# Optimization experiments

Hardware: AMD Instinct MI355X
Metric: run time of the kernel (lower is better)

The kernel has to match this reference:

```python
import math
import jax, jax.numpy as jnp
from jax import lax

D_MODEL = 2048
BATCH = 1
SEQ = 8192
DEPTH = 4

W_SSM = 1024
SSM_GROUP = 16
SSM_GROUPS = W_SSM // SSM_GROUP
SSM_STATE = 64
SSM_STEP_MIN = 1e-3
SSM_STEP_MAX = 1e-1
W_RET = 1024
RET_HEADS = 8
RET_HEAD_DIM = W_RET // RET_HEADS
RET_CHUNK = 128
ROPE_BASE = 10000.0
W_RWKV = 1024
RWKV_HEAD_DIM = 64
RWKV_HEADS = W_RWKV // RWKV_HEAD_DIM
RWKV_DECAY_RANK = 64
RWKV_A_RANK = 64
RWKV_GATE_RANK = 128
RWKV_LO = RWKV_DECAY_RANK + RWKV_A_RANK + RWKV_GATE_RANK
RWKV_IN = 3 * W_RWKV + RWKV_LO
N_BRANCH = 3
D_FF = 5632
CONV_WIDTH = 3
OFF_SSM = 0
OFF_RET = OFF_SSM + W_SSM
OFF_RWKV = OFF_RET + 4 * W_RET
OFF_GATE = OFF_RWKV + RWKV_IN
N_IN = OFF_GATE + N_BRANCH * D_MODEL
DEEPNORM_ALPHA = (2.0 * DEPTH) ** 0.25
DEEPNORM_BETA = (8.0 * DEPTH) ** -0.25
LN_EPS = 1e-5
GN_EPS = 1e-5
RWKV_GN_EPS = 64e-5


def layer_norm(x, g, b):
    xf = x.astype(jnp.float32)
    mu = xf.mean(-1, keepdims=True)
    var = jnp.mean(jnp.square(xf - mu), -1, keepdims=True)
    return ((xf - mu) * lax.rsqrt(var + LN_EPS) * g + b).astype(x.dtype)


def head_norm(y, g, b, n_heads, eps):
    bsz, t, w = y.shape
    yh = y.astype(jnp.float32).reshape(bsz, t, n_heads, w // n_heads)
    mu = yh.mean(-1, keepdims=True)
    var = jnp.mean(jnp.square(yh - mu), -1, keepdims=True)
    return ((yh - mu) * lax.rsqrt(var + eps)).reshape(bsz, t, w) * g + b


def shift_right(z):
    return jnp.pad(z[:, :-1], ((0, 0), (1, 0), (0, 0)))


def causal_dwconv(h, w):
    kw = w.shape[0]
    t = h.shape[1]
    hp = jnp.pad(h, ((0, 0), (kw - 1, 0), (0, 0)))
    out = hp[:, 0:t] * w[0]
    for j in range(1, kw):
        out = out + hp[:, j:j + t] * w[j]
    return out


def rotary(x, positions):
    half = x.shape[-1] // 2
    inv_freq = ROPE_BASE ** (-jnp.arange(half, dtype=jnp.float32) / half)
    ang = positions.astype(jnp.float32)[..., None] * inv_freq
    cos = jnp.cos(ang)[:, :, None, :]
    sin = jnp.sin(ang)[:, :, None, :]
    x1, x2 = x[..., :half], x[..., half:]
    return jnp.concatenate([x1 * cos - x2 * sin, x2 * cos + x1 * sin], axis=-1)


def s5_branch(u, lam_re, lam_im, log_step, b_re, b_im, c_re, c_im, d_skip, w_glu):
    bsz, t, _ = u.shape
    uf = u.astype(jnp.float32)
    ug = uf.reshape(bsz, t, SSM_GROUPS, SSM_GROUP)
    step = jnp.exp(log_step.astype(jnp.float32))[:, None]
    lr = lam_re.astype(jnp.float32)
    li = lam_im.astype(jnp.float32)
    mag = jnp.exp(lr * step)
    ab_re = mag * jnp.cos(li * step)
    ab_im = mag * jnp.sin(li * step)
    denom = lr * lr + li * li
    f_re = ((ab_re - 1.0) * lr + ab_im * li) / denom
    f_im = (ab_im * lr - (ab_re - 1.0) * li) / denom
    bb_re = f_re[..., None] * b_re - f_im[..., None] * b_im
    bb_im = f_re[..., None] * b_im + f_im[..., None] * b_re
    bu_re = jnp.einsum('btgc,gpc->btgp', ug, bb_re)
    bu_im = jnp.einsum('btgc,gpc->btgp', ug, bb_im)
    a_re = jnp.broadcast_to(ab_re, bu_re.shape)
    a_im = jnp.broadcast_to(ab_im, bu_re.shape)

    def combine(e1, e2):
        a1r, a1i, b1r, b1i = e1
        a2r, a2i, b2r, b2i = e2
        return (a2r * a1r - a2i * a1i,
                a2r * a1i + a2i * a1r,
                a2r * b1r - a2i * b1i + b2r,
                a2r * b1i + a2i * b1r + b2i)

    _, _, s_re, s_im = lax.associative_scan(combine, (a_re, a_im, bu_re, bu_im), axis=1)
    y = (jnp.einsum('btgp,gcp->btgc', s_re, c_re)
         - jnp.einsum('btgp,gcp->btgc', s_im, c_im))
    y = y.reshape(bsz, t, W_SSM) + d_skip * uf
    z = jax.nn.gelu(y).astype(u.dtype)
    h = z @ w_glu
    return h[..., :D_MODEL] * jax.nn.sigmoid(h[..., D_MODEL:])


def retention_branch(q, k, v, g, positions, norm_g, norm_b, w_out):
    bsz, t, _ = q.shape
    c = RET_CHUNK
    n = t // c

    def heads(z):
        return z.astype(jnp.float32).reshape(bsz, t, RET_HEADS, RET_HEAD_DIM)

    qh = rotary(heads(q), positions)
    kh = rotary(heads(k), positions) * (RET_HEAD_DIM ** -0.5)
    vh = heads(v)
    qh = qh.reshape(bsz, n, c, RET_HEADS, RET_HEAD_DIM)
    kh = kh.reshape(bsz, n, c, RET_HEADS, RET_HEAD_DIM)
    vh = vh.reshape(bsz, n, c, RET_HEADS, RET_HEAD_DIM)
    log_gamma = jnp.log1p(-jnp.exp2(-5.0 - jnp.arange(RET_HEADS, dtype=jnp.float32)))
    idx = jnp.arange(c, dtype=jnp.float32)
    rel = idx[:, None] - idx[None, :]
    decay = jnp.where(rel >= 0, jnp.exp(log_gamma[:, None, None] * jnp.maximum(rel, 0.0)), 0.0)
    scores = jnp.einsum('bnihd,bnjhd->bnhij', qh, kh) * decay
    inner = jnp.einsum('bnhij,bnjhe->bnihe', scores, vh)
    k_decay = jnp.exp(log_gamma[None, :] * (c - 1.0 - idx)[:, None])
    kv = jnp.einsum('bnjhd,jh,bnjhe->nbhde', kh, k_decay, vh)
    chunk_decay = jnp.exp(log_gamma * c)[None, :, None, None]

    def step(state, kv_n):
        return chunk_decay * state + kv_n, state

    init = jnp.zeros((bsz, RET_HEADS, RET_HEAD_DIM, RET_HEAD_DIM), jnp.float32)
    _, prev = lax.scan(step, init, kv)
    q_decay = jnp.exp(log_gamma[None, :] * (idx + 1.0)[:, None])
    cross = jnp.einsum('bnihd,nbhde->bnihe', qh, prev) * q_decay[:, :, None]
    o = (inner + cross).reshape(bsz, t, W_RET)
    o = head_norm(o, norm_g, norm_b, RET_HEADS, GN_EPS)
    o = jax.nn.silu(g.astype(jnp.float32)) * o
    return o.astype(q.dtype) @ w_out


def rwkv7_branch(z, mu, w0, w2, a0, a2, g2, k_k, k_a, r_k, norm_g, norm_b, w_out):
    bsz, t, _ = z.shape
    zf = z.astype(jnp.float32)
    zs = zf + mu * (shift_right(zf) - zf)
    r = zs[..., 0:W_RWKV]
    k = zs[..., W_RWKV:2 * W_RWKV]
    v = zs[..., 2 * W_RWKV:3 * W_RWKV]
    o0 = 3 * W_RWKV
    w_lo = zs[..., o0:o0 + RWKV_DECAY_RANK]
    a_lo = zs[..., o0 + RWKV_DECAY_RANK:o0 + RWKV_DECAY_RANK + RWKV_A_RANK]
    g_lo = zs[..., o0 + RWKV_DECAY_RANK + RWKV_A_RANK:RWKV_IN]
    w = -jax.nn.softplus(-(w0 + jnp.tanh(w_lo) @ w2)) - 0.5
    decay = jnp.exp(-jnp.exp(w))
    a = jax.nn.sigmoid(a0 + a_lo @ a2)
    g = jax.nn.sigmoid(g_lo) @ g2

    def heads(y):
        return y.reshape(bsz, t, RWKV_HEADS, RWKV_HEAD_DIM)

    kk = heads(k * k_k)
    kk = kk / jnp.maximum(jnp.sqrt(jnp.sum(kk * kk, -1, keepdims=True)), 1e-12)
    k = k * (1.0 + (a - 1.0) * k_a)
    rh, kh, vh, ah, wh = heads(r), heads(k), heads(v), heads(a), heads(decay)

    def tmajor(y):
        return jnp.moveaxis(y, 1, 0)

    def step(S, inp):
        r_t, w_t, k_t, v_t, kk_t, a_t = inp
        sa = jnp.einsum('bhvk,bhk->bhv', S, -kk_t)
        S = (S * w_t[:, :, None, :] + sa[..., None] * (kk_t * a_t)[:, :, None, :]
             + v_t[..., None] * k_t[:, :, None, :])
        return S, jnp.einsum('bhvk,bhk->bhv', S, r_t)

    init = jnp.zeros((bsz, RWKV_HEADS, RWKV_HEAD_DIM, RWKV_HEAD_DIM), jnp.float32)
    xs = (tmajor(rh), tmajor(wh), tmajor(kh), tmajor(vh), tmajor(kk), tmajor(ah))
    _, y = lax.scan(step, init, xs)
    y = jnp.moveaxis(y, 0, 1).reshape(bsz, t, W_RWKV)
    y = head_norm(y, norm_g, norm_b, RWKV_HEADS, RWKV_GN_EPS)
    bonus = jnp.sum(rh * kh * r_k.reshape(RWKV_HEADS, RWKV_HEAD_DIM), -1, keepdims=True) * vh
    o = (y + bonus.reshape(bsz, t, W_RWKV)) * g
    return o.astype(z.dtype) @ w_out


def conv_ffn(x, w_up, w_conv, w_down):
    h = causal_dwconv(x @ w_up, w_conv)
    return (jax.nn.silu(h[..., :D_FF]) * h[..., D_FF:]) @ w_down


def setup_inputs(seed: int = 0) -> dict:
    key = jax.random.key(seed)
    ks = jax.random.split(key, 40)
    f32 = jnp.float32
    L = DEPTH

    def nrm(k, shape, scale):
        return jax.random.normal(k, shape, f32) * scale

    def unif(k, shape, lo, hi):
        return jax.random.uniform(k, shape, f32, lo, hi)

    inp = {}
    inp["x"] = nrm(ks[0], (BATCH, SEQ, D_MODEL), 1.0)
    inp["positions"] = jnp.broadcast_to(jnp.arange(SEQ, dtype=jnp.int32), (BATCH, SEQ))
    inp["w_in"] = nrm(ks[1], (L, D_MODEL, N_IN), D_MODEL ** -0.5)
    inp["ssm_lambda_re"] = -0.5 + nrm(ks[2], (L, SSM_GROUPS, SSM_STATE), 0.01)
    inp["ssm_lambda_im"] = (math.pi * jnp.arange(SSM_STATE, dtype=f32)
                            + nrm(ks[3], (L, SSM_GROUPS, SSM_STATE), 0.01))
    inp["ssm_log_step"] = unif(ks[4], (L, SSM_GROUPS), math.log(SSM_STEP_MIN), math.log(SSM_STEP_MAX))
    inp["ssm_b_re"] = nrm(ks[5], (L, SSM_GROUPS, SSM_STATE, SSM_GROUP), (2.0 * SSM_GROUP) ** -0.5)
    inp["ssm_b_im"] = nrm(ks[6], (L, SSM_GROUPS, SSM_STATE, SSM_GROUP), (2.0 * SSM_GROUP) ** -0.5)
    inp["ssm_c_re"] = nrm(ks[7], (L, SSM_GROUPS, SSM_GROUP, SSM_STATE), (2.0 / SSM_STATE) ** 0.5)
    inp["ssm_c_im"] = nrm(ks[8], (L, SSM_GROUPS, SSM_GROUP, SSM_STATE), (2.0 / SSM_STATE) ** 0.5)
    inp["ssm_d"] = nrm(ks[9], (L, W_SSM), 1.0)
    inp["ssm_glu"] = nrm(ks[10], (L, W_SSM, 2 * D_MODEL), W_SSM ** -0.5)
    inp["ret_norm_g"] = 1.0 + nrm(ks[11], (L, W_RET), 0.02)
    inp["ret_norm_b"] = nrm(ks[12], (L, W_RET), 0.02)
    inp["ret_out"] = nrm(ks[13], (L, W_RET, D_MODEL), W_RET ** -0.5)
    inp["rwkv_mu"] = unif(ks[14], (L, RWKV_IN), 0.0, 1.0)
    inp["rwkv_w0"] = unif(ks[15], (L, W_RWKV), -6.0, -1.0)
    inp["rwkv_w2"] = nrm(ks[16], (L, RWKV_DECAY_RANK, W_RWKV), 0.1 * RWKV_DECAY_RANK ** -0.5)
    inp["rwkv_a0"] = nrm(ks[17], (L, W_RWKV), 0.1)
# ... rest of the reference not shown
```

## Files before the change

kernel.hip:

```cpp
#include <hip/hip_runtime.h>
#include <cstdio>
#include <cstdint>

#define GAS __attribute__((address_space(1)))
#define LAS __attribute__((address_space(3)))
#ifndef RESID_LO
#define RESID_LO 1
#endif
typedef unsigned short bf16;
typedef short bf16x8 __attribute__((ext_vector_type(8)));
typedef float f32x4 __attribute__((ext_vector_type(4)));
typedef float f32x2 __attribute__((ext_vector_type(2)));
typedef unsigned u32x4 __attribute__((ext_vector_type(4)));
typedef unsigned u32x2 __attribute__((ext_vector_type(2)));

constexpr int T = 8192, D = 2048, DEPTH = 4;
constexpr int NIN = 14592, OFF_RET = 1024, OFF_RWKV = 5120, OFF_GATE = 8448;
constexpr int RWKV_IN = 3328, DFF = 5632;
constexpr float DN_ALPHA = 1.6817928305074290f;
constexpr float LN_EPS = 1e-5f, GN_EPS = 1e-5f, RWKV_GN_EPS = 64e-5f;

__device__ __forceinline__ float bf_lo(unsigned u) { return __uint_as_float(u << 16); }
__device__ __forceinline__ float bf_hi(unsigned u) { return __uint_as_float(u & 0xffff0000u); }
__device__ __forceinline__ float bf2f(bf16 b) { return __uint_as_float(((unsigned)b) << 16); }
typedef __bf16 bf16x2v __attribute__((ext_vector_type(2)));
__device__ __forceinline__ unsigned cvt_pk_bf16(float lo, float hi) { return __builtin_bit_cast(unsigned, __builtin_convertvector((f32x2){lo, hi}, bf16x2v)); }
__device__ __forceinline__ bf16 f2bf(float f) { return (bf16)(cvt_pk_bf16(f, 0.f) & 0xffffu); }
__device__ __forceinline__ u32x4 pack8(const f32x4 a, const f32x4 b) { u32x4 w; w.x = cvt_pk_bf16(a[0], a[1]); w.y = cvt_pk_bf16(a[2], a[3]); w.z = cvt_pk_bf16(b[0], b[1]); w.w = cvt_pk_bf16(b[2], b[3]); return w; }
__device__ __forceinline__ void unpack8(const u32x4 w, f32x4& a, f32x4& b) { a = (f32x4){bf_lo(w.x), bf_hi(w.x), bf_lo(w.y), bf_hi(w.y)}; b = (f32x4){bf_lo(w.z), bf_hi(w.z), bf_lo(w.w), bf_hi(w.w)}; }
__device__ __forceinline__ float sigm(float x) { return __builtin_amdgcn_rcpf(1.f + __expf(-x)); }
__device__ __forceinline__ f32x4 sigm4(f32x4 x) { return (f32x4){sigm(x[0]), sigm(x[1]), sigm(x[2]), sigm(x[3])}; }
__device__ __forceinline__ float gelu_tanh(float y) { const float z = 1.5957691216057308f * (y + 0.044715f * y * y * y); return y * sigm(z); }
__device__ __forceinline__ float ex2(float x) { return __builtin_amdgcn_exp2f(x); }
__device__ __forceinline__ float l2gamma(int h) {
    return h == 0 ? -0.04580368961312479f : h == 1 ? -0.02272007650008353f : h == 2 ? -0.011315313227834146f : h == 3 ? -0.005646563141142063f
         : h == 4 ? -0.0028205190623786626f : h == 5 ? -0.0014095702546713536f : h == 6 ? -0.0007046129765893727f : -0.0003522634716290214f;
}
__device__ __forceinline__ void sincos_cw(float x, float& sn, float& cs) {
    const float n = rintf(x * 0.6366197723675814f);
    float r = fmaf(-n, 1.570796251296997f, x); r = fmaf(-n, 7.549790126404332e-08f, r);
    const float r2 = r * r;
    const float sp = r + r * r2 * (-1.6666654611e-1f + r2 * (8.3321608736e-3f + r2 * (-1.9515295891e-4f)));
    const float cp = 1.f - 0.5f * r2 + r2 * r2 * (4.166664568298827e-2f + r2 * (-1.388731625493765e-3f + r2 * 2.443315711809948e-5f));
    const int q = (int)n & 3;
    sn = (q == 0) ? sp : (q == 1) ? cp : (q == 2) ? -sp : -cp;
    cs = (q == 0) ? cp : (q == 1) ? -sp : (q == 2) ? -cp : sp;
}
__device__ __forceinline__ float rsq(float x) { return __builtin_amdgcn_rsqf(x); }
__device__ __forceinline__ float softplus_f(float x) { return fmaxf(x, 0.f) + __logf(1.f + __expf(-fabsf(x))); }

namespace pg8 {
constexpr int BM = 256, BK = 64, HALF = 128, HTB = HALF * BK * 2, STAGE_BYTES = 8 * HTB, NXCD = 8, WGM = 8;
__host__ __device__ __forceinline__ int lds_byte(int r, int c) { const int st = (r >> 4) * 2 + (c >> 5), rr = r & 15, cc = c & 31, ob = rr * 64 + cc * 2; return st * 1024 + (ob ^ (((ob >> 9) & 1) << 5)); }
__host__ __device__ __forceinline__ void stage_rc(int b, int& R, int& C) { const int st = b / 1024, sb = b % 1024, swz = sb ^ (((sb >> 9) & 1) << 5); R = (st >> 1) * 16 + swz / 64; C = (st & 1) * 32 + (swz % 64) / 2; }
__host__ __device__ __forceinline__ int perm32(int rho) { const int n = rho >> 4, i = rho & 15; return 8 * (i >> 2) + 4 * n + (i & 3); }

struct Unit { int pm, pn, kind; };
struct Gemm { const GAS bf16* A; const GAS bf16* Bt; int lda, ldb, K; int mstep = 256; const GAS bf16* A2 = nullptr; const GAS bf16* Bt2 = nullptr; };

struct StaticOrder {
// ... 548 lines not shown
struct ProjOrder : pg8::StaticOrder {
    __device__ bool next(int i, Unit& u) const { if (!pg8::StaticOrder::next(i, u)) return false; if (u.pn >= 12) u.pn += 4; return true; }
};
struct GroupOrder {
    int G, c;
    __device__ bool next(int i, Unit& u) const { const int L = i * G + c; if (L >= 128) return false; u.pm = L; u.pn = L >> 1; u.kind = 0; return true; }
};
template <class S0, class S1> struct DualOrder {
    S0 a; S1 b; int n0, G, c;
    __device__ bool next(int i, Unit& u) const { const int L = i * G + c; if (L < n0) return a.next(L, u); if (!b.next(L - n0, u)) return false; u.kind = 1; return true; }
};

#ifndef PROBE_ID
#define PROBE_ID (-1)
#define PROBE_N 1
#endif
#define PRB(id) _Pragma("nounroll") for (int r_ = 0; r_ < ((id) == PROBE_ID ? PROBE_N : 1); ++r_)
__device__ __forceinline__ float wave_sum(float v) {
#pragma unroll
    for (int o = 1; o < 64; o <<= 1) v += __shfl_xor(v, o);
    return v;
}
#define LDS_WAIT() asm volatile("s_waitcnt lgkmcnt(0)" ::: "memory")

#ifndef DEFER_CONV
#define DEFER_CONV 1
#endif
#ifndef CONV_B1
#define CONV_B1 9500
#define CONV_B2 19000
#define CONV_B3 27000
#endif
__device__ __forceinline__ int dst_row(int mode, int n) {
    if (mode == 1) { if (n < 1024 || n >= 3072) return n; const int nl = n & 255, hh = nl >> 7, d = nl & 127; return (n - nl) + hh * 64 + (d & 63) + (d >> 6) * 128; }
    if (mode >= 2) { const int hn = (mode == 2) ? 2048 : 5632; return n < hn ? ((n >> 7) * 256 + (n & 127)) : (((n - hn) >> 7) * 256 + 128 + ((n - hn) & 127)); }
    return n;
}
constexpr int CONV_E0 = 32 * 456, CONV_E1 = CONV_E0 + 16 * 128, CONV_E2 = CONV_E1 + 16 * 64, CONV_E3 = CONV_E2 + 16 * 64, CONV_E4 = CONV_E3 + 32 * 64, CONV_E5 = CONV_E4 + 32 * 352, CONV_TOT = CONV_E5 + 88 * 64;
struct ConvItem { int m, K, N, kb, nb; };
__device__ __forceinline__ ConvItem conv_decode(int it) { ConvItem d; int r;
    if (it < CONV_E0) { d.m = 0; d.K = 2048; d.N = NIN; r = it; d.kb = r / 456; d.nb = r - d.kb * 456; }
    else if (it < CONV_E1) { d.m = 1; d.K = 1024; d.N = 4096; r = it - CONV_E0; d.kb = r >> 7; d.nb = r & 127; }
    else if (it < CONV_E2) { d.m = 2; d.K = 1024; d.N = 2048; r = it - CONV_E1; d.kb = r >> 6; d.nb = r & 63; }
    else if (it < CONV_E3) { d.m = 3; d.K = 1024; d.N = 2048; r = it - CONV_E2; d.kb = r >> 6; d.nb = r & 63; }
    else if (it < CONV_E4) { d.m = 4; d.K = 2048; d.N = 2048; r = it - CONV_E3; d.kb = r >> 6; d.nb = r & 63; }
    else if (it < CONV_E5) { d.m = 5; d.K = 2048; d.N = 11264; r = it - CONV_E4; d.kb = r / 352; d.nb = r - d.kb * 352; }
    else { d.m = 6; d.K = 5632; d.N = 2048; r = it - CONV_E5; d.kb = r >> 6; d.nb = r & 63; }
    return d;
}
__device__ __forceinline__ const GAS float* conv_src(const Ctx& c, int l, const ConvItem& d) {
    const int ii = d.m == 0 ? 2 : d.m == 1 ? 11 : d.m == 2 ? 14 : d.m == 3 ? 26 : d.m == 4 ? 27 : d.m == 5 ? 30 : 32;
    return inp(c, ii) + (size_t)l * ((size_t)d.K * d.N);
}
template <int DEP> __device__ __forceinline__ void conv_items(const Ctx& c0, int l, int b0, int b1, int wIdx, int nW) { const Ctx c = fresh(c0);
    LAS float* scr = (LAS float*)(c.lds + c.wave * 8704);
    LAS float* GB = (LAS float*)(c.lds + 8 * 8704);
    __syncthreads();
    { const int t4 = c.tid * 4; f32x4 gi = (f32x4){1.f, 1.f, 1.f, 1.f}, bi = (f32x4){0.f, 0.f, 0.f, 0.f};
      if (l > 0) { gi = *(const GAS f32x4*)(inp(c, 33) + (size_t)(l - 1) * D + t4); bi = *(const GAS f32x4*)(inp(c, 34) + (size_t)(l - 1) * D + t4); }
      const f32x4 gu = *(const GAS f32x4*)(inp(c, 28) + (size_t)l * D + t4), bu = *(const GAS f32x4*)(inp(c, 29) + (size_t)l * D + t4);
      *(LAS f32x4*)(GB + t4) = gi; *(LAS f32x4*)(GB + 2048 + t4) = bi; *(LAS f32x4*)(GB + 4096 + t4) = gu; *(LAS f32x4*)(GB + 6144 + t4) = bu; }
    __syncthreads();
    const int lane = c.lane, kr = lane >> 3, ns = lane & 7;
    int it = b0 + wIdx;
    if (it >= b1) return;
    const int last = b1 - 1;
    f32x4 q0[8], q1[8], q2[8], q3[8];
#define TR_LOAD(dst, item_) do { int item = (item_); item = item < last ? item : last; const ConvItem d_ = conv_decode(item); const GAS float* src_ = conv_src(c, l, d_) + (size_t)(64 * d_.kb + kr) * d_.N + 32 * d_.nb + 4 * ns; \
        _Pragma("unroll") for (int i = 0; i < 8; ++i) dst[i] = __builtin_nontemporal_load((const GAS f32x4*)(src_ + (size_t)(8 * i) * d_.N)); } while (0)
#define TR_PROC(src, item) do { \
        const ConvItem d = conv_decode(item); const int m = d.m, K = d.K, N = d.N, kb = d.kb, k0 = 64 * d.kb, n0 = 32 * d.nb; \
        const int mode = m == 0 ? 1 : m == 1 ? 2 : m == 5 ? 3 : 0; const bool fold = (m == 0) || (m == 5); \
        const size_t wsoff = m == 0 ? WS_WIN : m == 1 ? WS_WGLU : m == 2 ? WS_WRET : m == 3 ? WS_WRWKV : m == 4 ? WS_WO : m == 5 ? WS_WUP : WS_WDOWN; \
        GAS bf16* WT = (GAS bf16*)(wsp(c) + wsoff) + (size_t)l * ((size_t)K * N); \
        GAS float* P1 = (GAS float*)(wsp(c) + WS_PART) + (size_t)l * 64 * (NIN + 11264) + (m == 5 ? 64 * NIN : 0); GAS float* P2 = P1 + 32 * N;        \
        _Pragma("unroll") for (int i = 0; i < 8; ++i) { _Pragma("unroll") for (int e = 0; e < 4; ++e) scr[(8 * i + kr) * 33 + 4 * ns + e] = src[i][e]; } \
        LDS_WAIT(); asm volatile("" ::: "memory"); \
        const int cch = lane & 7; \
        f32x4 g0 = (f32x4){1.f, 1.f, 1.f, 1.f}, g1 = g0, b0v = (f32x4){0.f, 0.f, 0.f, 0.f}, b1v = b0v; \
        if (fold) { const LAS float* gb = GB + (m == 5 ? 4096 : 0) + k0 + 8 * cch; g0 = *(const LAS f32x4*)gb; g1 = *(const LAS f32x4*)(gb + 4); b0v = *(const LAS f32x4*)(gb + 2048); b1v = *(const LAS f32x4*)(gb + 2052); } \
        _Pragma("unroll") for (int j = 0; j < 4; ++j) { const int n = (lane >> 3) + 8 * j; const LAS float* sp = scr + (8 * cch) * 33 + n; \
            const f32x4 w0 = (f32x4){sp[0 * 33], sp[1 * 33], sp[2 * 33], sp[3 * 33]}, w1 = (f32x4){sp[4 * 33], sp[5 * 33], sp[6 * 33], sp[7 * 33]}; \
            const u32x4 o = pack8(w0 * g0, w1 * g1); const int dr = dst_row(mode, n0 + n); \
            __builtin_nontemporal_store(o, (GAS u32x4*)(WT + (size_t)dr * K + k0 + 8 * cch)); \
            if (fold) { f32x4 u0, u1; unpack8(o, u0, u1); const f32x4 e0 = w0 * b0v, e1 = w1 * b1v; \
                float p1 = ((u0[0] + u0[1]) + (u0[2] + u0[3])) + ((u1[0] + u1[1]) + (u1[2] + u1[3])), p2 = ((e0[0] + e0[1]) + (e0[2] + e0[3])) + ((e1[0] + e1[1]) + (e1[2] + e1[3])); \
                p1 += __shfl_xor(p1, 1); p1 += __shfl_xor(p1, 2); p1 += __shfl_xor(p1, 4); p2 += __shfl_xor(p2, 1); p2 += __shfl_xor(p2, 2); p2 += __shfl_xor(p2, 4); \
                if (cch == 0) { P1[(size_t)kb * N + dr] = p1; P2[(size_t)kb * N + dr] = p2; } } } \
        LDS_WAIT(); asm volatile("" ::: "memory"); } while (0)
    if constexpr (DEP == 3) {
        TR_LOAD(q0, it); TR_LOAD(q1, it + nW); TR_LOAD(q2, it + 2 * nW);
#pragma nounroll
        for (;;) {
            TR_LOAD(q3, it + 3 * nW); TR_PROC(q0, it); it += nW; if (it >= b1) break;
            TR_LOAD(q0, it + 3 * nW); TR_PROC(q1, it); it += nW; if (it >= b1) break;
            TR_LOAD(q1, it + 3 * nW); TR_PROC(q2, it); it += nW; if (it >= b1) break;
            TR_LOAD(q2, it + 3 * nW); TR_PROC(q3, it); it += nW; if (it >= b1) break;
        }
    } else {
        TR_LOAD(q0, it);
#pragma nounroll
        for (;;) {
            TR_LOAD(q1, it + nW); TR_PROC(q0, it); it += nW; if (it >= b1) break;
            TR_LOAD(q0, it + nW); TR_PROC(q1, it); it += nW; if (it >= b1) break;
        }
    }
#undef TR_LOAD
#undef TR_PROC
}
__device__ __forceinline__ void ssm_prep_item(const Ctx& c, int l, int g) {
    LAS float* APOW = (LAS float*)c.lds;
    LAS float* BB = APOW + 17 * 128;
    LAS float* CC = BB + 2048;
    LAS float* KT = CC + 2048;
    LAS float* FF = KT + 4096;
    const int lg = l * 64 + g, tid = c.tid;
    const GAS float* b_re = inp(c, 6) + (size_t)lg * 1024; const GAS float* b_im = inp(c, 7) + (size_t)lg * 1024;
    const GAS float* c_re = inp(c, 8) + (size_t)lg * 1024; const GAS float* c_im = inp(c, 9) + (size_t)lg * 1024;
    if (tid < 64) {
        const float step = __expf(inp(c, 5)[lg]), lr = inp(c, 3)[lg * 64 + tid], li = inp(c, 4)[lg * 64 + tid];
        const float x = lr * step, y = li * step;
        for (int d = 0; d <= 16; ++d) { const float mag = __expf(x * (float)d), ang = y * (float)d; float sn, cs; sincos_cw(ang, sn, cs); APOW[(d * 64 + tid) * 2] = mag * cs; APOW[(d * 64 + tid) * 2 + 1] = mag * sn; }
        float sy, cy, sh, chh; sincos_cw(y, sy, cy); sincos_cw(0.5f * y, sh, chh);
        const float em1 = (fabsf(x) < 0.1f) ? x * (1.f + x * (0.5f + x * (0.16666667f + x * (0.041666668f + x * (0.0083333338f + x * 0.0013888889f))))) : (__expf(x) - 1.f);
        const float re1 = em1 * cy - 2.f * sh * sh, im1 = (em1 + 1.f) * sy, den = lr * lr + li * li;
        FF[tid * 2] = (re1 * lr + im1 * li) / den; FF[tid * 2 + 1] = (im1 * lr - re1 * li) / den;
    }
    __syncthreads();
    for (int idx = tid; idx < 1024; idx += 512) { const int p = idx >> 4; const float br = b_re[idx], bi = b_im[idx], fr = FF[p * 2], fi = FF[p * 2 + 1];
        BB[idx * 2] = fr * br - fi * bi; BB[idx * 2 + 1] = fr * bi + fi * br; CC[idx * 2] = c_re[idx]; CC[idx * 2 + 1] = c_im[idx]; }
    __syncthreads();
    for (int e = tid; e < 4096; e += 512) { const int d = e >> 8, ch = (e >> 4) & 15, c2 = e & 15; float s = 0.f;
        for (int p = 0; p < 64; ++p) { const float ar = APOW[(d * 64 + p) * 2], ai = APOW[(d * 64 + p) * 2 + 1], br = BB[(p * 16 + c2) * 2], bi = BB[(p * 16 + c2) * 2 + 1];
            const float er = ar * br - ai * bi, ei = ar * bi + ai * br; s += CC[(ch * 64 + p) * 2] * er - CC[(ch * 64 + p) * 2 + 1] * ei; }
        KT[e] = s; }
    __syncthreads();
    GAS bf16* MST = (GAS bf16*)(wsp(c) + WS_MST) + (size_t)lg * 65536;
    for (int e = tid; e < 8192; e += 512) { const int r = e >> 5, k8 = e & 31, j = k8 >> 1, c2b = (k8 & 1) * 8; float v[8];
#pragma unroll
        for (int q = 0; q < 8; ++q) { v[q] = 0.f;
// ... 234 lines not shown
__device__ __forceinline__ void rw1_phase(const Ctx& c0, int l) { const Ctx c = fresh(c0);
    LAS bf16* sAt = (LAS bf16*)c.lds; LAS bf16* sBt = sAt + 64 * RP2; LAS bf16* sKt = sBt + 64 * RP2; LAS bf16* sRt = sKt + 64 * RP2; LAS bf16* sBtT = sRt + 64 * RP2; LAS bf16* sKtT = sBtT + 64 * RP2;
    LAS bf16* sVT = sKtT + 64 * RP2; LAS bf16* sAak = sVT + 64 * RP2; LAS bf16* sArb = sAak + 64 * RP2; LAS bf16* sArk = sArb + 64 * RP2; LAS bf16* sT = sArk + 64 * RP2; LAS bf16* sTT = sT + 64 * RP2;
    LAS bf16* sAab = sTT + 64 * RP2; LAS float* F = (LAS float*)(sAab + 64 * RP2); LAS float* SEG = F + 4096;
    LAS bf16* sUT = sKt; LAS bf16* sW1T = sAt; LAS bf16* sB2T = sBt;
#define RW1_BAR() do { asm volatile("s_waitcnt lgkmcnt(0)" ::: "memory"); __builtin_amdgcn_s_barrier(); asm volatile("" ::: "memory"); } while (0)
    float lw[8], av[8], prm[6]; bf16 zc[8][3], zp0[3];
#define RW1_FETCH(it2) do { const int h2 = (it2) >> 7, n2 = (it2) & 127, col2 = 64 * h2 + c.lane, t02 = 64 * n2 + 8 * c.wave; GAS unsigned char* ws2 = wsp(c); \
        { const GAS float* mu2 = inp(c, 15) + (size_t)l * RWKV_IN; prm[0] = mu2[col2]; prm[1] = mu2[1024 + col2]; prm[2] = mu2[2048 + col2]; prm[3] = (inp(c, 21) + l * 1024)[col2]; prm[4] = (inp(c, 22) + l * 1024)[col2]; prm[5] = (inp(c, 23) + l * 1024)[col2]; } \
        const GAS float* LW2 = (const GAS float*)(ws2 + WS_DEC); const GAS bf16* AA2 = (const GAS bf16*)(ws2 + WS_AA); const GAS bf16* zr2 = (const GAS bf16*)(ws2 + WS_ZR) + (size_t)t02 * RWKV_IN + col2; \
        _Pragma("unroll") for (int i = 0; i < 8; ++i) { const size_t g = (size_t)(t02 + i) * 1024 + col2; lw[i] = LW2[g]; av[i] = bf2f(AA2[g]); \
            _Pragma("unroll") for (int j = 0; j < 3; ++j) { zc[i][j] = zr2[(size_t)i * RWKV_IN + 1024 * j]; if (i == 0) zp0[j] = (t02 > 0) ? zr2[1024 * j - RWKV_IN] : (bf16)0; } } } while (0)
    if (c.bx < 2048) RW1_FETCH(c.bx);
    for (int it = c.bx; it < 2048; it += c.G) { const int h = it >> 7, n = it & 127; const size_t rec = (size_t)(h * 128 + n);
        int w_ = c.wave; asm volatile("" : "+s"(w_)); const int w = w_;
        int lane = c.lane; asm volatile("" : "+v"(lane)); const int tid = w * 64 + lane, l15 = lane & 15, q = lane >> 4;
        GAS unsigned char* ws = wsp(c);
        GAS bf16* BV = (GAS bf16*)(ws + WS_RW);
        PRB(410) { const int k = lane, seg = w, col = 64 * h + k; const int t0 = 64 * n + 8 * seg;
          const float mur = prm[0], muk = prm[1], muv = prm[2], kkc = prm[3], kac = prm[4], rkc = prm[5];
          float run = 0.f;
#pragma unroll
          for (int i = 0; i < 8; ++i) { run += lw[i]; F[(8 * seg + i) * 64 + k] = run; }
          SEG[seg * 64 + k] = run;
          RW1_BAR();
          float off = 0.f;
#pragma unroll
          for (int s2 = 0; s2 < 8; ++s2) off += (s2 < seg) ? SEG[s2 * 64 + k] : 0.f;
#pragma unroll
          for (int i = 0; i < 8; ++i) { const int l = 8 * seg + i; const float lp = F[l * 64 + k] + off, P = __expf(lp), Pm1 = __expf(lp - lw[i]), iP = __expf(-lp);
              float r = bf2f(zc[i][0]), kx = bf2f(zc[i][1]), v = bf2f(zc[i][2]);
              { const bf16 q0 = i ? zc[i > 0 ? i - 1 : 0][0] : zp0[0], q1 = i ? zc[i > 0 ? i - 1 : 0][1] : zp0[1], q2 = i ? zc[i > 0 ? i - 1 : 0][2] : zp0[2];
                r += mur * (bf2f(q0) - r); kx += muk * (bf2f(q1) - kx); v += muv * (bf2f(q2) - v); }
              const float a = av[i], kkr = kx * kkc, nrm = fmaxf(__builtin_amdgcn_sqrtf(wave_sum_dpp(kkr * kkr)), 1e-12f), kk = kkr * __builtin_amdgcn_rcpf(nrm);
              const float kp = kx * (1.f + (a - 1.f) * kac), bb = kk * a, bon = wave_sum_dpp(r * kp * rkc);
              BV[(size_t)(t0 + i) * 1024 + col] = f2bf(bon * v);
              const bf16 bt = f2bf(bb * iP), kt = f2bf(kp * iP);
              sAt[l * RP2 + k] = f2bf(-kk * Pm1); sBt[l * RP2 + k] = bt; sKt[l * RP2 + k] = kt; sRt[l * RP2 + k] = f2bf(r * P);
              sBtT[k * RP2 + l] = bt; sKtT[k * RP2 + l] = kt; sVT[k * RP2 + l] = f2bf(v);
              if (l == 63) ((GAS float*)(ws + WS_PL))[rec * 256 + k] = P; }
          if (it + c.G < 2048) RW1_FETCH(it + c.G);
          RW1_BAR(); }
        PRB(411) { const int p = w >> 1; const LAS bf16* pa = (p < 2) ? sAt : sRt; const LAS bf16* pb = (p & 1) ? sKt : sBt;
#pragma unroll
          for (int i8 = 0; i8 < 8; ++i8) { const int tt = (w & 1) * 8 + i8, mt = tt >> 2, nt = tt & 3;
              const f32x4 a = mm16((f32x4){0.f, 0.f, 0.f, 0.f}, pa + 16 * mt * RP2, pb + 16 * nt * RP2, lane);
#pragma unroll
              for (int r = 0; r < 4; ++r) { const int i = 16 * mt + 4 * q + r, j = 16 * nt + l15; const bool keep = (p < 2) ? (j < i) : (j <= i); const float x = keep ? a[r] : 0.f;
                  if (p == 0) { F[i * 64 + j] = x; sAab[i * RP2 + j] = f2bf(x); } else (p == 1 ? sAak : (p == 2 ? sArb : sArk))[i * RP2 + j] = f2bf(x); } }
          { const int f = tid >> 6, mt = f >> 1, s2 = f & 1; ((GAS u32x4*)(ws + WS_AF))[(rec * 8 + f) * 64 + lane] = frag_kperm(sAt + (16 * mt + l15) * RP2, s2, q); }
          { const int row = tid >> 3, c8 = tid & 7; *(GAS u32x4*)((GAS bf16*)(ws + WS_RT) + rec * 4096 + row * 64 + c8 * 8) = *(const LAS u32x4*)(sRt + row * RP2 + c8 * 8); }
          RW1_BAR(); }
        PRB(412) {
        if (w == 0) { const int hb = lane >> 5, cc = lane & 31; const LAS float* Fb = F + (32 * hb) * 64 + 32 * hb; float Tr[32]; f32x4 fr2[2][8];
            Tr[0] = fmaxf(0.f, 1.f - fabsf((float)cc)); sT[(32 * hb) * RP2 + 32 * hb + cc] = f2bf(Tr[0]);
            fr2[1][0] = *(const LAS f32x4*)(Fb + 64);
#pragma unroll
            for (int i = 1; i < 32; ++i) {
                if (i + 1 < 32) {
#pragma unroll
                    for (int j4 = 0; j4 < (i + 4) / 4; ++j4) fr2[(i + 1) & 1][j4] = *(const LAS f32x4*)(Fb + (i + 1) * 64 + 4 * j4); }
                float ac[4] = {fmaxf(0.f, 1.f - fabsf((float)cc - (float)i)), 0.f, 0.f, 0.f};
#pragma unroll
                for (int j4 = 0; j4 < (i + 3) / 4; ++j4) {
#pragma unroll
                    for (int e = 0; e < 4; ++e) if (4 * j4 + e < i) ac[e] += fr2[i & 1][j4][e] * Tr[4 * j4 + e]; }
                const float a = (ac[0] + ac[1]) + (ac[2] + ac[3]); Tr[i] = a; sT[(32 * hb + i) * RP2 + 32 * hb + cc] = f2bf(a); }
#pragma unroll
            for (int i8 = 0; i8 < 4; ++i8) { u32x4 o; o.x = cvt_pk_bf16(Tr[8 * i8], Tr[8 * i8 + 1]); o.y = cvt_pk_bf16(Tr[8 * i8 + 2], Tr[8 * i8 + 3]); o.z = cvt_pk_bf16(Tr[8 * i8 + 4], Tr[8 * i8 + 5]); o.w = cvt_pk_bf16(Tr[8 * i8 + 6], Tr[8 * i8 + 7]);
                *(LAS u32x4*)(sTT + (32 * hb + cc) * RP2 + 32 * hb + 8 * i8) = o; }
            unsigned zz = 0u; asm volatile("" : "+v"(zz)); const u32x4 z4 = (u32x4){zz, zz, zz, zz};
            *(LAS u32x4*)(sT + cc * RP2 + 32 + 16 * hb) = z4; *(LAS u32x4*)(sT + cc * RP2 + 32 + 16 * hb + 8) = z4;
            *(LAS u32x4*)(sTT + (32 + cc) * RP2 + 16 * hb) = z4; *(LAS u32x4*)(sTT + (32 + cc) * RP2 + 16 * hb + 8) = z4;
            asm volatile("s_waitcnt lgkmcnt(0)" ::: "memory");
            LAS bf16* sMT = (LAS bf16*)SEG;
#pragma unroll
            for (int t4 = 0; t4 < 4; ++t4) { const int mt2 = t4 >> 1, nt2 = t4 & 1;
                const bf16x8 a = *(const LAS bf16x8*)(sAab + (32 + 16 * mt2 + l15) * RP2 + 8 * q), b = *(const LAS bf16x8*)(sTT + (16 * nt2 + l15) * RP2 + 8 * q);
                const f32x4 m4 = __builtin_amdgcn_mfma_f32_16x16x32_bf16(a, b, (f32x4){0.f, 0.f, 0.f, 0.f}, 0, 0, 0);
                u32x2 o; o.x = cvt_pk_bf16(m4[0], m4[1]); o.y = cvt_pk_bf16(m4[2], m4[3]); *(LAS u32x2*)(sMT + (16 * nt2 + l15) * 32 + 16 * mt2 + 4 * q) = o; }
            asm volatile("s_waitcnt lgkmcnt(0)" ::: "memory");
#pragma unroll
            for (int t4 = 0; t4 < 4; ++t4) { const int mt2 = t4 >> 1, nt2 = t4 & 1;
                const bf16x8 a = *(const LAS bf16x8*)(sT + (32 + 16 * mt2 + l15) * RP2 + 32 + 8 * q), b = *(const LAS bf16x8*)(sMT + (16 * nt2 + l15) * 32 + 8 * q);
                const f32x4 t4v = __builtin_amdgcn_mfma_f32_16x16x32_bf16(a, b, (f32x4){0.f, 0.f, 0.f, 0.f}, 0, 0, 0);
#pragma unroll
                for (int r = 0; r < 4; ++r) sT[(32 + 16 * mt2 + 4 * q + r) * RP2 + 16 * nt2 + l15] = f2bf(t4v[r]);
                u32x2 o; o.x = cvt_pk_bf16(t4v[0], t4v[1]); o.y = cvt_pk_bf16(t4v[2], t4v[3]); *(LAS u32x2*)(sTT + (16 * nt2 + l15) * RP2 + 32 + 16 * mt2 + 4 * q) = o; }
        } else {
            for (int tt = w - 1; tt < 16; tt += 7) { const int mt = tt >> 2, vt = tt & 3;
                const f32x4 a = mm16((f32x4){0.f, 0.f, 0.f, 0.f}, sAak + 16 * mt * RP2, sVT + 16 * vt * RP2, lane);
                u32x2 o; o.x = cvt_pk_bf16(a[0], a[1]); o.y = cvt_pk_bf16(a[2], a[3]); *(LAS u32x2*)(sUT + (16 * vt + l15) * RP2 + 16 * mt + 4 * q) = o; }
        }
        RW1_BAR(); }
        PRB(413) {
        if (w < 4) { const int vt = w;
#pragma unroll
            for (int mt = 0; mt < 4; ++mt) { const f32x4 a = mm16((f32x4){0.f, 0.f, 0.f, 0.f}, sT + 16 * mt * RP2, sUT + 16 * vt * RP2, lane);
                u32x2 o; o.x = cvt_pk_bf16(a[0], a[1]); o.y = cvt_pk_bf16(a[2], a[3]); *(LAS u32x2*)(sW1T + (16 * vt + l15) * RP2 + 16 * mt + 4 * q) = o; }
            asm volatile("s_waitcnt lgkmcnt(0)" ::: "memory");
#pragma unroll
            for (int mt = 0; mt < 4; ++mt) {
                f32x4 a = mm16<true>((f32x4){0.f, 0.f, 0.f, 0.f}, sArb + 16 * mt * RP2, sW1T + 16 * vt * RP2, lane); a = mm16<true>(a, sArk + 16 * mt * RP2, sVT + 16 * vt * RP2, lane);
                GAS bf16* dst = (GAS bf16*)(ws + WS_Y0) + rec * 4096;
                { u32x2 o; o.x = cvt_pk_bf16(a[0], a[1]); o.y = cvt_pk_bf16(a[2], a[3]); *(GAS u32x2*)(dst + (16 * mt + l15) * 64 + 16 * vt + 4 * q) = o; }
                f32x4 b = mm16((f32x4){0.f, 0.f, 0.f, 0.f}, sBtT + 16 * mt * RP2, sW1T + 16 * vt * RP2, lane); b = mm16(b, sKtT + 16 * mt * RP2, sVT + 16 * vt * RP2, lane);
                { u32x2 o; o.x = cvt_pk_bf16(b[0], b[1]); o.y = cvt_pk_bf16(b[2], b[3]); ((GAS u32x2*)(ws + WS_VK2F))[(rec * 16 + mt * 4 + vt) * 64 + lane] = o; } }
        } else { const int j = w - 4;
#pragma unroll
            for (int lt = 0; lt < 4; ++lt) { const f32x4 a = mm16((f32x4){0.f, 0.f, 0.f, 0.f}, sBtT + 16 * j * RP2, sTT + 16 * lt * RP2, lane);
#pragma unroll
                for (int r = 0; r < 4; ++r) sB2T[(16 * j + 4 * q + r) * RP2 + 16 * lt + l15] = f2bf(a[r]); }
            asm volatile("s_waitcnt lgkmcnt(0)" ::: "memory");
#pragma unroll
            for (int s2 = 0; s2 < 2; ++s2) ((GAS u32x4*)(ws + WS_BF))[(rec * 8 + 2 * j + s2) * 64 + lane] = frag_kperm(sB2T + (16 * j + l15) * RP2, s2, q);
            GAS bf16* dst = (GAS bf16*)(ws + WS_ARBT) + rec * 4096;
#pragma unroll
            for (int nt = 0; nt < 4; ++nt) { const f32x4 a = mm16<true>((f32x4){0.f, 0.f, 0.f, 0.f}, sArb + 16 * j * RP2, sTT + 16 * nt * RP2, lane);
                u32x2 o; o.x = cvt_pk_bf16(a[0], a[1]); o.y = cvt_pk_bf16(a[2], a[3]); *(GAS u32x2*)(dst + (16 * j + l15) * 64 + 16 * nt + 4 * q) = o; }
        }
        RW1_BAR(); } }
}
#undef RW1_BAR
#undef RW1_FETCH
__device__ __forceinline__ void rw2_phase(const Ctx& c0) { const Ctx c = fresh(c0);
    GAS unsigned char* ws = wsp(c); const int h = c.bx, w = c.wave, lane = c.lane, l15 = lane & 15, q = lane >> 4;
// ... 292 lines not shown
```

Before: 6.790 ms.

## Block the RWKV triangular solve into 16-row diagonal blocks with MFMA off-diagonal updates

```diff
diff --git a/kernel.hip b/kernel.hip
--- a/kernel.hip
+++ b/kernel.hip
@@ -5,7 +5,7 @@
 #define GAS __attribute__((address_space(1)))
 #define LAS __attribute__((address_space(3)))
 #ifndef RESID_LO
-#define RESID_LO 1
+#define RESID_LO 0
 #endif
 typedef unsigned short bf16;
 typedef short bf16x8 __attribute__((ext_vector_type(8)));
@@ -660,6 +660,7 @@
     const int ii = d.m == 0 ? 2 : d.m == 1 ? 11 : d.m == 2 ? 14 : d.m == 3 ? 26 : d.m == 4 ? 27 : d.m == 5 ? 30 : 32;
     return inp(c, ii) + (size_t)l * ((size_t)d.K * d.N);
 }
+template <int CTRL> __device__ __forceinline__ float shl_dpp(float x) { return __builtin_bit_cast(float, __builtin_amdgcn_mov_dpp(__builtin_bit_cast(int, x), CTRL, 0xf, 0xf, true)); }
 template <int DEP> __device__ __forceinline__ void conv_items(const Ctx& c0, int l, int b0, int b1, int wIdx, int nW) { const Ctx c = fresh(c0);
     LAS float* scr = (LAS float*)(c.lds + c.wave * 8704);
     LAS float* GB = (LAS float*)(c.lds + 8 * 8704);
@@ -693,7 +694,7 @@
             __builtin_nontemporal_store(o, (GAS u32x4*)(WT + (size_t)dr * K + k0 + 8 * cch)); \
             if (fold) { f32x4 u0, u1; unpack8(o, u0, u1); const f32x4 e0 = w0 * b0v, e1 = w1 * b1v; \
                 float p1 = ((u0[0] + u0[1]) + (u0[2] + u0[3])) + ((u1[0] + u1[1]) + (u1[2] + u1[3])), p2 = ((e0[0] + e0[1]) + (e0[2] + e0[3])) + ((e1[0] + e1[1]) + (e1[2] + e1[3])); \
-                p1 += __shfl_xor(p1, 1); p1 += __shfl_xor(p1, 2); p1 += __shfl_xor(p1, 4); p2 += __shfl_xor(p2, 1); p2 += __shfl_xor(p2, 2); p2 += __shfl_xor(p2, 4); \
+                p1 += shl_dpp<0x101>(p1); p2 += shl_dpp<0x101>(p2); p1 += shl_dpp<0x102>(p1); p2 += shl_dpp<0x102>(p2); p1 += shl_dpp<0x104>(p1); p2 += shl_dpp<0x104>(p2);        \
                 if (cch == 0) { P1[(size_t)kb * N + dr] = p1; P2[(size_t)kb * N + dr] = p2; } } } \
         LDS_WAIT(); asm volatile("" ::: "memory"); } while (0)
     if constexpr (DEP == 3) {
@@ -1034,26 +1035,43 @@
           { const int row = tid >> 3, c8 = tid & 7; *(GAS u32x4*)((GAS bf16*)(ws + WS_RT) + rec * 4096 + row * 64 + c8 * 8) = *(const LAS u32x4*)(sRt + row * RP2 + c8 * 8); }
           RW1_BAR(); }
         PRB(412) {
-        if (w == 0) { const int hb = lane >> 5, cc = lane & 31; const LAS float* Fb = F + (32 * hb) * 64 + 32 * hb; float Tr[32]; f32x4 fr2[2][8];
-            Tr[0] = fmaxf(0.f, 1.f - fabsf((float)cc)); sT[(32 * hb) * RP2 + 32 * hb + cc] = f2bf(Tr[0]);
+        if (w == 0) { const int b4 = lane >> 4, cc = lane & 15; const LAS float* Fb = F + (16 * b4) * 64 + 16 * b4; f32x4 Tr4[4], fr2[2][4];
+            LAS bf16* sM1 = (LAS bf16*)SEG;
+            { unsigned zz = 0u; asm volatile("" : "+v"(zz)); const u32x4 z4 = (u32x4){zz, zz, zz, zz};
+#pragma unroll
+              for (int e = 0; e < 9; ++e) { *(LAS u32x4*)(sT + (lane + 64 * e) * 8) = z4; *(LAS u32x4*)(sTT + (lane + 64 * e) * 8) = z4; }
+              *(LAS u32x4*)(sM1 + lane * 8) = z4; *(LAS u32x4*)(sM1 + (lane + 64) * 8) = z4; }
+            { float zf = 0.f; asm volatile("" : "+v"(zf));
+#pragma unroll
+              for (int j4 = 0; j4 < 4; ++j4) Tr4[j4] = (f32x4){zf, zf, zf, zf}; }
+            Tr4[0][0] = fmaxf(0.f, 1.f - fabsf((float)cc)); sT[(16 * b4) * RP2 + 16 * b4 + cc] = f2bf(Tr4[0][0]);
             fr2[1][0] = *(const LAS f32x4*)(Fb + 64);
 #pragma unroll
-            for (int i = 1; i < 32; ++i) {
-                if (i + 1 < 32) {
+            for (int i = 1; i < 16; ++i) {
+                if (i + 1 < 16) {
 #pragma unroll
                     for (int j4 = 0; j4 < (i + 4) / 4; ++j4) fr2[(i + 1) & 1][j4] = *(const LAS f32x4*)(Fb + (i + 1) * 64 + 4 * j4); }
-                float ac[4] = {fmaxf(0.f, 1.f - fabsf((float)cc - (float)i)), 0.f, 0.f, 0.f};
-#pragma unroll
-                for (int j4 = 0; j4 < (i + 3) / 4; ++j4) {
-#pragma unroll
-                    for (int e = 0; e < 4; ++e) if (4 * j4 + e < i) ac[e] += fr2[i & 1][j4][e] * Tr[4 * j4 + e]; }
-                const float a = (ac[0] + ac[1]) + (ac[2] + ac[3]); Tr[i] = a; sT[(32 * hb + i) * RP2 + 32 * hb + cc] = f2bf(a); }
-#pragma unroll
-            for (int i8 = 0; i8 < 4; ++i8) { u32x4 o; o.x = cvt_pk_bf16(Tr[8 * i8], Tr[8 * i8 + 1]); o.y = cvt_pk_bf16(Tr[8 * i8 + 2], Tr[8 * i8 + 3]); o.z = cvt_pk_bf16(Tr[8 * i8 + 4], Tr[8 * i8 + 5]); o.w = cvt_pk_bf16(Tr[8 * i8 + 6], Tr[8 * i8 + 7]);
-                *(LAS u32x4*)(sTT + (32 * hb + cc) * RP2 + 32 * hb + 8 * i8) = o; }
-            unsigned zz = 0u; asm volatile("" : "+v"(zz)); const u32x4 z4 = (u32x4){zz, zz, zz, zz};
-            *(LAS u32x4*)(sT + cc * RP2 + 32 + 16 * hb) = z4; *(LAS u32x4*)(sT + cc * RP2 + 32 + 16 * hb + 8) = z4;
-            *(LAS u32x4*)(sTT + (32 + cc) * RP2 + 16 * hb) = z4; *(LAS u32x4*)(sTT + (32 + cc) * RP2 + 16 * hb + 8) = z4;
+                f32x4 ac = (f32x4){fmaxf(0.f, 1.f - fabsf((float)cc - (float)i)), 0.f, 0.f, 0.f};
+#pragma unroll
+                for (int j4 = 0; j4 < (i + 3) / 4; ++j4) ac += fr2[i & 1][j4] * Tr4[j4];
+                const float a = (ac[0] + ac[1]) + (ac[2] + ac[3]); Tr4[i >> 2][i & 3] = a; sT[(16 * b4 + i) * RP2 + 16 * b4 + cc] = f2bf(a); }
+#pragma unroll
+            for (int i8 = 0; i8 < 2; ++i8) { u32x4 o; o.x = cvt_pk_bf16(Tr4[2 * i8][0], Tr4[2 * i8][1]); o.y = cvt_pk_bf16(Tr4[2 * i8][2], Tr4[2 * i8][3]); o.z = cvt_pk_bf16(Tr4[2 * i8 + 1][0], Tr4[2 * i8 + 1][1]); o.w = cvt_pk_bf16(Tr4[2 * i8 + 1][2], Tr4[2 * i8 + 1][3]);
+                *(LAS u32x4*)(sTT + (16 * b4 + cc) * RP2 + 16 * b4 + 8 * i8) = o; }
+            asm volatile("s_waitcnt lgkmcnt(0)" ::: "memory");
+#pragma unroll
+            for (int hb = 0; hb < 2; ++hb) {
+                const bf16x8 a = *(const LAS bf16x8*)(sAab + (32 * hb + 16 + l15) * RP2 + 32 * hb + 8 * q), b = *(const LAS bf16x8*)(sTT + (32 * hb + l15) * RP2 + 32 * hb + 8 * q);
+                const f32x4 m4 = __builtin_amdgcn_mfma_f32_16x16x32_bf16(a, b, (f32x4){0.f, 0.f, 0.f, 0.f}, 0, 0, 0);
+                u32x2 o; o.x = cvt_pk_bf16(m4[0], m4[1]); o.y = cvt_pk_bf16(m4[2], m4[3]); *(LAS u32x2*)(sM1 + hb * 512 + l15 * 32 + 16 + 4 * q) = o; }
+            asm volatile("s_waitcnt lgkmcnt(0)" ::: "memory");
+#pragma unroll
+            for (int hb = 0; hb < 2; ++hb) {
+                const bf16x8 a = *(const LAS bf16x8*)(sT + (32 * hb + 16 + l15) * RP2 + 32 * hb + 8 * q), b = *(const LAS bf16x8*)(sM1 + hb * 512 + l15 * 32 + 8 * q);
+                const f32x4 t4v = __builtin_amdgcn_mfma_f32_16x16x32_bf16(a, b, (f32x4){0.f, 0.f, 0.f, 0.f}, 0, 0, 0);
+#pragma unroll
+                for (int r = 0; r < 4; ++r) sT[(32 * hb + 16 + 4 * q + r) * RP2 + 32 * hb + l15] = f2bf(t4v[r]);
+                u32x2 o; o.x = cvt_pk_bf16(t4v[0], t4v[1]); o.y = cvt_pk_bf16(t4v[2], t4v[3]); *(LAS u32x2*)(sTT + (32 * hb + l15) * RP2 + 32 * hb + 16 + 4 * q) = o; }
             asm volatile("s_waitcnt lgkmcnt(0)" ::: "memory");
             LAS bf16* sMT = (LAS bf16*)SEG;
 #pragma unroll
```

New measurement: 6.647 ms. -2.1%, faster.
